# Kernel optimization log

Measured on AMD Instinct MI355X. Metric: run time of the kernel, lower is better.

The kernel has to match this reference:

```python
import math
import jax, jax.numpy as jnp
from jax import lax

D_MODEL = 2048
BATCH = 4
SEQ = 8192
DEPTH = 4
DEC_BATCH = 8
DEC_SEQ = 64
PAST_LEN = 4096

CHUNK = 64
N_MIXERS = 2
N_MLA = (DEPTH + 1) // 2
N_SSM = DEPTH // 2
N_HEADS = 16
QK_NOPE = 128
QK_ROPE = 64
QK_HEAD = QK_NOPE + QK_ROPE
V_HEAD = 128
Q_LORA = 512
KV_LORA = 256
ROPE_THETA = 10000.0
Q_BLOCK = 128
SSM_GROUP = 16
N_GROUPS = D_MODEL // SSM_GROUP
SSM_STATE = 64
SSM_BLOCK = CHUNK
DT_MIN = 0.001
DT_MAX = 0.1
D_FF = 5632
CONV_W = 3
EPS = 1e-6


def rms_norm(x, g):
    xf = x.astype(jnp.float32)
    y = xf * lax.rsqrt(jnp.mean(xf * xf, axis=-1, keepdims=True) + EPS)
    return (y * g.astype(jnp.float32)).astype(x.dtype)


def modulate(x, shift, scale):
    return x * (1 + scale[:, None, :]) + shift[:, None, :]


def rope(x, pos):
    half = QK_ROPE // 2
    inv = ROPE_THETA ** (-jnp.arange(half, dtype=jnp.float32) / half)
    ang = pos.astype(jnp.float32)[:, None] * inv[None, :]
    cos = jnp.cos(ang)[None, :, None, :]
    sin = jnp.sin(ang)[None, :, None, :]
    xf = x.astype(jnp.float32)
    x1, x2 = xf[..., :half], xf[..., half:]
    return jnp.concatenate([x1 * cos - x2 * sin, x1 * sin + x2 * cos], axis=-1).astype(x.dtype)


def chunk_causal_attention(q, k, v, q_pos, k_pos):
    scale = QK_HEAD ** -0.5
    k_chunk = k_pos // CHUNK

    def block(args):
        qb, pb = args
        s = jnp.einsum('bqhe,bkhe->bhqk', qb, k, preferred_element_type=jnp.float32) * scale
        allowed = k_chunk[None, :] <= (pb // CHUNK)[:, None]
        s = jnp.where(allowed[None, None], s, -jnp.inf)
        p = jax.nn.softmax(s, axis=-1).astype(v.dtype)
        return jnp.einsum('bhqk,bkhd->bqhd', p, v)

    B, Lq = q.shape[:2]
    if Lq <= Q_BLOCK:
        return block((q, q_pos))
    nb = Lq // Q_BLOCK
    qb = q.reshape(B, nb, Q_BLOCK, N_HEADS, QK_HEAD).transpose(1, 0, 2, 3, 4)
    pb = q_pos.reshape(nb, Q_BLOCK)
    o = lax.map(block, (qb, pb))
    return o.transpose(1, 0, 2, 3, 4).reshape(B, Lq, N_HEADS, V_HEAD)


def mla_keys_values(ckv, krope, w_ukv, g_kn, pos):
    B, L, _ = ckv.shape
    kv = (ckv @ w_ukv).reshape(B, L, N_HEADS, QK_NOPE + V_HEAD)
    k_nope, v = kv[..., :QK_NOPE], kv[..., QK_NOPE:]
    k_rope = jnp.broadcast_to(krope[:, :, None, :], (B, L, N_HEADS, QK_ROPE)).astype(k_nope.dtype)
    k = rms_norm(jnp.concatenate([k_nope, k_rope], axis=-1), g_kn)
    k = jnp.concatenate([k[..., :QK_NOPE], rope(k[..., QK_NOPE:], pos)], axis=-1)
    return k, v


def mla_mixer(h, past, i, prm):
    B, L, _ = h.shape
    P = 0 if past is None else past[0].shape[1]
    q_pos = P + jnp.arange(L, dtype=jnp.int32)
    q = rms_norm(h @ prm['mla_w_dq'][i], prm['mla_g_qa'][i]) @ prm['mla_w_uq'][i]
    q = rms_norm(q.reshape(B, L, N_HEADS, QK_HEAD), prm['mla_g_qn'][i])
    q = jnp.concatenate([q[..., :QK_NOPE], rope(q[..., QK_NOPE:], q_pos)], axis=-1)
    kv_a = h @ prm['mla_w_dkv'][i]
    ckv = rms_norm(kv_a[..., :KV_LORA], prm['mla_g_kva'][i])
    krope = kv_a[..., KV_LORA:]
    if past is None:
        ckv_all, krope_all = ckv, krope
    else:
        ckv_all = jnp.concatenate([past[0].astype(ckv.dtype), ckv], axis=1)
        krope_all = jnp.concatenate([past[1].astype(krope.dtype), krope], axis=1)
    k_pos = jnp.arange(P + L, dtype=jnp.int32)
    k, v = mla_keys_values(ckv_all, krope_all, prm['mla_w_ukv'][i], prm['mla_g_kn'][i], k_pos)
    o = chunk_causal_attention(q, k, v, q_pos, k_pos)
    out = o.reshape(B, L, N_HEADS * V_HEAD) @ prm['mla_w_o'][i]
    return out, ckv, krope


def linear_combine(left, right):
    a1, b1 = left
    a2, b2 = right
    return a1 * a2, a2 * b1 + b2


def s5_scan(u, h0, A_bar, B_bar, C):
    Bsz, L = u.shape[:2]
    blk = math.gcd(L, SSM_BLOCK)
    nb = L // blk
    ub = u.reshape(Bsz, nb, blk, N_GROUPS, SSM_GROUP).transpose(1, 0, 2, 3, 4)
    a = jnp.broadcast_to(A_bar[None, None], (1, blk, N_GROUPS, SSM_STATE))

    def step(h, u_blk):
        bu = jnp.einsum('blgp,gnp->blgn', u_blk.astype(jnp.complex64), B_bar)
        a_cum, x = lax.associative_scan(linear_combine, (a, bu), axis=1)
        x = x + a_cum * h[:, None]
        y = jnp.einsum('blgn,gpn->blgp', x, C).real
        return x[:, -1], y

    h_last, y = lax.scan(step, h0, ub)
    y = y.transpose(1, 0, 2, 3, 4).reshape(Bsz, L, N_GROUPS * SSM_GROUP)
    return y, h_last


def s5_mixer(h, past, i, prm):
    B, L, _ = h.shape
    A = lax.complex(prm['s5_a_re'][i].astype(jnp.float32), prm['s5_a_im'][i].astype(jnp.float32))
    dt = jnp.exp(prm['s5_log_dt'][i].astype(jnp.float32))[:, None]
    A_bar = jnp.exp(A * dt)
    Bc = lax.complex(prm['s5_b_re'][i].astype(jnp.float32), prm['s5_b_im'][i].astype(jnp.float32))
    B_bar = ((A_bar - 1) / A)[..., None] * Bc
    C = lax.complex(prm['s5_c_re'][i].astype(jnp.float32), prm['s5_c_im'][i].astype(jnp.float32))
    if past is None:
        h0 = jnp.zeros((B, N_GROUPS, SSM_STATE), jnp.complex64)
    else:
        h0 = lax.complex(past[0].astype(jnp.float32), past[1].astype(jnp.float32))
    u = h.astype(jnp.float32)
    y, h_last = s5_scan(u.reshape(B, L, N_GROUPS, SSM_GROUP), h0, A_bar, B_bar, C)
    y = y + prm['s5_d'][i].astype(jnp.float32) * u
    z = jax.nn.gelu(y).astype(h.dtype)
    out = (z @ prm['s5_w_glu'][i]) * jax.nn.sigmoid(z @ prm['s5_w_gate'][i])
    return out, h_last.real.astype(h.dtype), h_last.imag.astype(h.dtype)


def conv_ffn(h, past, l, prm):
    B, L, _ = h.shape
    g = h @ prm['ffn_w_gate'][l]
    if past is None:
        past = jnp.zeros((B, CONV_W - 1, D_FF), g.dtype)
    gp = jnp.concatenate([past.astype(g.dtype), g], axis=1)
    w = prm['ffn_conv_w'][l]
    gc = prm['ffn_conv_b'][l] + w[0] * gp[:, 0:L]
    for k in range(1, CONV_W):
        gc = gc + w[k] * gp[:, k:k + L]
    out = (jax.nn.silu(gc) * (h @ prm['ffn_w_up'][l])) @ prm['ffn_w_down'][l]
    return out, gp[:, L:]


def run_layer(l, x, c, mix_past, conv_past, prm):
    mod = jax.nn.silu(c) @ prm['w_mod'][l] + prm['b_mod'][l]
    sh_m, sc_m, gt_m, sh_f, sc_f, gt_f = jnp.split(mod, 6, axis=-1)
    h = modulate(rms_norm(x, prm['g_norm_mix'][l]), sh_m, sc_m)
    i = l // N_MIXERS
    if l % N_MIXERS == 0:
        out, s1, s2 = mla_mixer(h, mix_past, i, prm)
    else:
        out, s1, s2 = s5_mixer(h, mix_past, i, prm)
    x = x + gt_m[:, None, :] * out
    h = modulate(rms_norm(x, prm['g_norm_ffn'][l]), sh_f, sc_f)
    out, conv_new = conv_ffn(h, conv_past, l, prm)
    x = x + gt_f[:, None, :] * out
    return x, s1, s2, conv_new


def setup_inputs(seed: int = 0) -> dict:
    key = jax.random.key(seed)
    ks = iter(jax.random.split(key, 48))

    def nrm(shape, scale):
        return jax.random.normal(next(ks), shape, jnp.float32) * scale

    def gain(shape):
        return 1.0 + nrm(shape, 0.02)

    n_idx = jnp.arange(SSM_STATE, dtype=jnp.float32)
    inp = {}
    inp['x_prompt'] = nrm((BATCH, SEQ, D_MODEL), 1.0)
    inp['x_sample'] = nrm((DEC_BATCH, DEC_SEQ, D_MODEL), 1.0)
    inp['cache_mla_ckv'] = nrm((N_MLA, DEC_BATCH, PAST_LEN, KV_LORA), 1.0)
    inp['cache_mla_krope'] = nrm((N_MLA, DEC_BATCH, PAST_LEN, QK_ROPE), 1.0)
    inp['state_s5_re'] = nrm((N_SSM, DEC_BATCH, N_GROUPS, SSM_STATE), 0.1)
    inp['state_s5_im'] = nrm((N_SSM, DEC_BATCH, N_GROUPS, SSM_STATE), 0.1)
    inp['cache_ffn_conv'] = nrm((DEPTH, DEC_BATCH, CONV_W - 1, D_FF), 1.0)
    inp['c_prompt'] = nrm((BATCH, D_MODEL), 1.0)
    inp['c_sample'] = nrm((DEC_BATCH, D_MODEL), 1.0)
    inp['w_mod'] = nrm((DEPTH, D_MODEL, 6 * D_MODEL), 0.5 * D_MODEL ** -0.5)
    inp['b_mod'] = nrm((DEPTH, 6 * D_MODEL), 0.01)
    inp['g_norm_mix'] = gain((DEPTH, D_MODEL))
    inp['g_norm_ffn'] = gain((DEPTH, D_MODEL))
    inp['mla_w_dq'] = nrm((N_MLA, D_MODEL, Q_LORA), D_MODEL ** -0.5)
    inp['mla_g_qa'] = gain((N_MLA, Q_LORA))
    inp['mla_w_uq'] = nrm((N_MLA, Q_LORA, N_HEADS * QK_HEAD), Q_LORA ** -0.5)
    inp['mla_g_qn'] = gain((N_MLA, QK_HEAD))
    inp['mla_w_dkv'] = nrm((N_MLA, D_MODEL, KV_LORA + QK_ROPE), D_MODEL ** -0.5)
    inp['mla_g_kva'] = gain((N_MLA, KV_LORA))
    inp['mla_w_ukv'] = nrm((N_MLA, KV_LORA, N_HEADS * (QK_NOPE + V_HEAD)), KV_LORA ** -0.5)
    inp['mla_g_kn'] = gain((N_MLA, QK_HEAD))
    inp['mla_w_o'] = nrm((N_MLA, N_HEADS * V_HEAD, D_MODEL), (N_HEADS * V_HEAD) ** -0.5)
    inp['s5_a_re'] = -0.5 - jnp.abs(nrm((N_SSM, N_GROUPS, SSM_STATE), 0.01))
    inp['s5_a_im'] = math.pi * n_idx + nrm((N_SSM, N_GROUPS, SSM_STATE), 0.01)
    inp['s5_log_dt'] = jax.random.uniform(next(ks), (N_SSM, N_GROUPS), jnp.float32, math.log(DT_MIN), math.log(DT_MAX))
    inp['s5_b_re'] = nrm((N_SSM, N_GROUPS, SSM_STATE, SSM_GROUP), (2 * SSM_GROUP) ** -0.5)
    inp['s5_b_im'] = nrm((N_SSM, N_GROUPS, SSM_STATE, SSM_GROUP), (2 * SSM_GROUP) ** -0.5)
    inp['s5_c_re'] = nrm((N_SSM, N_GROUPS, SSM_GROUP, SSM_STATE), (2 * SSM_STATE) ** -0.5)
    inp['s5_c_im'] = nrm((N_SSM, N_GROUPS, SSM_GROUP, SSM_STATE), (2 * SSM_STATE) ** -0.5)
    inp['s5_d'] = nrm((N_SSM, D_MODEL), 1.0)
    inp['s5_w_glu'] = nrm((N_SSM, D_MODEL, D_MODEL), D_MODEL ** -0.5)
    inp['s5_w_gate'] = nrm((N_SSM, D_MODEL, D_MODEL), D_MODEL ** -0.5)
    inp['ffn_w_gate'] = nrm((DEPTH, D_MODEL, D_FF), D_MODEL ** -0.5)
    inp['ffn_w_up'] = nrm((DEPTH, D_MODEL, D_FF), D_MODEL ** -0.5)
    inp['ffn_conv_w'] = nrm((DEPTH, CONV_W, D_FF), CONV_W ** -0.5)
    inp['ffn_conv_b'] = nrm((DEPTH, D_FF), 0.01)
    inp['ffn_w_down'] = nrm((DEPTH, D_FF, D_MODEL), D_FF ** -0.5)
    return inp


# ... rest of the reference not shown
```

## Files before the change

### kernel.hip

```cpp
#include <hip/hip_runtime.h>
#include <cstdio>
#include <cstdint>

#ifndef MK_PER_PHASE
#define MK_PER_PHASE 0
#endif

#define LAS __attribute__((address_space(3)))
#define GAS __attribute__((address_space(1)))
typedef unsigned short bf16_t;
typedef short bf16x8 __attribute__((ext_vector_type(8)));
typedef short s16x4 __attribute__((ext_vector_type(4)));
typedef float f32x4 __attribute__((ext_vector_type(4)));
typedef float f32x2 __attribute__((ext_vector_type(2)));
typedef float f32x16 __attribute__((ext_vector_type(16)));
typedef unsigned u32x4 __attribute__((ext_vector_type(4)));
typedef unsigned u32x2 __attribute__((ext_vector_type(2)));

constexpr int DM = 2048, NPROMPT = 32768, NTOK = 33280, SEQ = 8192, DSEQ = 64, PAST = 4096, SKV = 4160, NKV = 66048, DFF = 5632;
constexpr int NH = 16, DQK = 192, QLORA = 512, KVLORA = 256;
constexpr int NSLOT = 12;
constexpr int NWAVES = 8;
constexpr float EPS = 1e-6f;
constexpr int NGRP = 128, NSUB = 2304;
// ... 27 lines not shown
constexpr size_t WS_QKVA = WS_KB;
constexpr size_t WS_G = WS_BIG;
constexpr size_t WS_HID = WS_BIG + 358 * MiB;
constexpr size_t WS_PART = WS_BIG + 716 * MiB;
constexpr size_t WS_PGU = WS_BIG + 764 * MiB;
constexpr size_t WS_UP = WS_BIG;
constexpr size_t WS_XLOC = WS_BIG + 216 * MiB;
constexpr size_t WS_END = WS_KB + 645 * MiB;
static_assert(WS_END <= 1536 * MiB, "workspace map");
static_assert(WS_HID + 358 * MiB <= WS_PART && WS_PART + 48 * MiB <= WS_PGU && WS_PGU + 48 * MiB <= WS_END && WS_XLOC + 144 * MiB <= WS_PART, "aliases");

constexpr int RING_BYTES = 131072;
constexpr int MISC_OFF = RING_BYTES;
constexpr int PAR_OFF = RING_BYTES + 1024 + 4096;
constexpr int LDS_BYTES = RING_BYTES + 1024 + 4096 + 2048;

#define RLX_AGENT __ATOMIC_RELAXED, __HIP_MEMORY_SCOPE_AGENT
#define LDS_WAIT() asm volatile("s_waitcnt lgkmcnt(0)" ::: "memory")
#define VM_WAIT() asm volatile("s_waitcnt vmcnt(0)" ::: "memory")

__device__ __forceinline__ unsigned cvt_pk_bf16(float lo, float hi) { unsigned r; asm volatile("v_cvt_pk_bf16_f32 %0, %1, %2" : "=v"(r) : "v"(lo), "v"(hi)); return r; }
__device__ __forceinline__ float bf_lo(unsigned w) { return __uint_as_float(w << 16); }
__device__ __forceinline__ float bf_hi(unsigned w) { return __uint_as_float(w & 0xffff0000u); }
__device__ __forceinline__ float bf1(bf16_t b) { return __uint_as_float(((unsigned)b) << 16); }
__device__ __forceinline__ float shx(float v, int m, int lane) { return __int_as_float(__builtin_amdgcn_ds_bpermute((lane ^ m) << 2, __float_as_int(v))); }
__device__ __forceinline__ float wave_sum(float v, int lane) {
#pragma unroll
    for (int o = 1; o < 64; o <<= 1) v += shx(v, o, lane);
    return v;
}
__device__ __forceinline__ float sum16(float v, int lane) {
#pragma unroll
    for (int o = 1; o < 16; o <<= 1) v += shx(v, o, lane);
    return v;
}
__device__ __forceinline__ int slot_of_row(int r) { return r < NPROMPT ? (r >> 13) : 4 + ((r - NPROMPT) >> 6); }
__device__ __forceinline__ float fast_sigmoid(float x) { return __builtin_amdgcn_rcpf(1.0f + __builtin_amdgcn_exp2f(-1.4426950408889634f * x)); }

#ifndef GEMM_SP2
#define GEMM_SP2 true
#endif
namespace pg8 {
constexpr int BM = 256, BK = 64, HALF = 128, HTB = HALF * BK * 2, STAGE_BYTES = 8 * HTB, NXCD = 8, WGM = 8;
__host__ __device__ __forceinline__ int lds_byte(int r, int c) { const int st = (r >> 4) * 2 + (c >> 5), rr = r & 15, cc = c & 31, ob = rr * 64 + cc * 2; return st * 1024 + (ob ^ (((ob >> 9) & 1) << 5)); }
__host__ __device__ __forceinline__ void stage_rc(int b, int& R, int& C) { const int st = b / 1024, sb = b % 1024, swz = sb ^ (((sb >> 9) & 1) << 5); R = (st >> 1) * 16 + swz / 64; C = (st & 1) * 32 + (swz % 64) / 2; }
__host__ __device__ __forceinline__ int perm32(int rho) { const int n = rho >> 4, i = rho & 15; return 8 * (i >> 2) + 4 * n + (i & 3); }

struct Unit { int pm, pn, ks; size_t koff; };
struct Gemm { const bf16_t* A; const bf16_t* Bt; int lda, ldb, K; size_t ksA, ksB, tsA, tsB; };
__device__ __forceinline__ Gemm gemm_rm(const bf16_t* A, const bf16_t* Bt, int lda, int ldb, int K) { return Gemm{A, Bt, lda, ldb, K, 128, 128, (size_t)512 * lda, (size_t)512 * ldb}; }
__device__ __forceinline__ size_t tiled_off(int row, int col, int nkt) { return (((size_t)(row >> 8) * nkt + (col >> 6)) * 256 + (row & 255)) * 64 + (col & 63); }

struct StaticOrder {
    int nM, nN, nwg, G, c, pnskip = 1 << 30, pnoff = 0;
    __device__ void init(int nM_, int nN_, int G_, int c_) { nM = nM_; nN = nN_; nwg = nM * nN; G = G_; c = c_; }
    __device__ bool next(int i, Unit& u) const {
        const long L = (long)i * G + c; if (L >= nwg) return false;
        int wgid = (int)L; { const int q = nwg / NXCD, r = nwg % NXCD, xcd = wgid % NXCD, off = wgid / NXCD; wgid = (xcd < r ? xcd * (q + 1) : r * (q + 1) + (xcd - r) * q) + off; }
        const int nig = WGM * nN, gid = wgid / nig, fm = gid * WGM, gsz = (nM - fm) < WGM ? (nM - fm) : WGM;
        u.pm = fm + ((wgid % nig) % gsz); { const int p_ = (wgid % nig) / gsz; u.pn = p_ + pnoff + (p_ >= pnskip ? 1 : 0); } u.ks = 0; u.koff = 0; return true;
    }
};
struct SplitOrder {
    int c, nN, nsplit; size_t kbytes;
    __device__ bool next(int i, Unit& u) const { if (i > 0 || c >= 2 * nN * nsplit) return false; const int ks = c % nsplit, t = c / nsplit; u.pm = 128 + t / nN; u.pn = t % nN; u.ks = ks; u.koff = ks * kbytes; return true; }
};
struct GroupOrder {
    int G, c;
    __device__ bool next(int i, Unit& u) const { const int L = i * G + c; if (L >= NGRP * 9) return false; const int g = L < NGRP * 8 ? L >> 3 : L - NGRP * 8, p = L < NGRP * 8 ? (L & 7) : 8;
        u.pm = 9 * g + p; u.pn = g; u.ks = 0; u.koff = 0; return true; }
};

template <class Epi, class Sched, bool ALIGN_EPI, bool SP2 = GEMM_SP2>
__device__ __forceinline__ void gemm_phase(LAS unsigned char* lds, const Gemm g, const Sched& S, const Epi& E, const int tid) {
    const int wid = __builtin_amdgcn_readfirstlane(tid >> 6), lane = tid & 63, wr = wid >> 2, wc = wid & 3, fr = lane & 15, fq = lane >> 4;
    const int K = g.K, nt = K / BK;
    unsigned voffA[2], voffB[2];
#pragma unroll
    for (int i = 0; i < 2; ++i) { int R, C; stage_rc(tid * 16 + i * 8192, R, C); const int Rb = Epi::PERM ? ((R & ~31) + perm32(R & 31)) : R;
        const int Ra = Epi::PERMA ? ((R & ~63) + ((R & 15) << 2) + ((R >> 4) & 3)) : R;
        voffA[i] = (unsigned)(Ra * g.lda + C) * 2u; voffB[i] = (unsigned)(Rb * g.ldb + C) * 2u; }
    const size_t kstepA = g.ksA, kstepB = g.ksB;
    const size_t hstepA = (size_t)HALF * g.lda * 2, hstepB = (size_t)HALF * g.ldb * 2;
    const size_t tstepA = g.tsA, tstepB = g.tsB;
    const unsigned ldsw = (unsigned)wid * 1024u;
    const int aoff = lds_byte(wr * 64 + fr, fq * 8), boff = lds_byte(wc * 32 + fr, fq * 8);
#define PG8_SA(b, h) (((b) * 2 + (h)) * HTB)
#define PG8_SB(b, h) ((4 + (b) * 2 + (h)) * HTB)
#define PG8_STAGE(bufoff, gbase, voff) do { _Pragma("unroll") for (int _i = 0; _i < 2; ++_i) \
        __builtin_amdgcn_global_load_lds((const unsigned*)((const char*)(gbase) + (voff)[_i]), (LAS unsigned*)(lds + (bufoff) + ldsw + _i * 8192), 16, 0, 0); } while (0)
#define PG8_LDA(dst, b, h) do { _Pragma("unroll") for (int m = 0; m < 4; ++m) _Pragma("unroll") for (int k = 0; k < 2; ++k) dst[m][k] = *(const LAS bf16x8*)(lds + PG8_SA(b, h) + aoff + m * 2048 + k * 1024); } while (0)
#define PG8_LDB(dst, b, h) do { _Pragma("unroll") for (int n = 0; n < 2; ++n) _Pragma("unroll") for (int k = 0; k < 2; ++k) dst[n][k] = *(const LAS bf16x8*)(lds + PG8_SB(b, h) + boff + n * 2048 + k * 1024); } while (0)
#define PG8_MMA(ai, bj, At, Bt) do { __builtin_amdgcn_s_setprio(1); _Pragma("unroll") for (int m = 0; m < 4; ++m) _Pragma("unroll") for (int n = 0; n < 2; ++n) _Pragma("unroll") for (int k = 0; k < 2; ++k) \
        acc[ai][bj][m][n] = __builtin_amdgcn_mfma_f32_16x16x32_bf16(Bt[n][k], At[m][k], acc[ai][bj][m][n], 0, 0, 0); __builtin_amdgcn_s_setprio(0); } while (0)
#define PG8_WAIT_V(n) asm volatile("s_waitcnt vmcnt(" #n ")" ::: "memory")
#define PG8_WAIT_L(n) asm volatile("s_waitcnt lgkmcnt(" #n ")" ::: "memory")
#define PG8_WAIT_VP(n) do { if constexpr (Epi::NPRE == 0) { PG8_WAIT_V(n); } else { static_assert(Epi::NPRE == 1 && n == 8, "counts"); if (pf) PG8_WAIT_V(9); else PG8_WAIT_V(8); } } while (0)
#define PG8_BAR __builtin_amdgcn_s_barrier()
#define PG8_SCHED __builtin_amdgcn_sched_barrier(0)
    Unit cur, nxt; int ui = 0;
    if (!S.next(0, cur)) return;
    f32x4 acc[2][2][4][2];
#pragma unroll
    for (int a = 0; a < 2; ++a)
#pragma unroll
        for (int b = 0; b < 2; ++b)
#pragma unroll
            for (int m = 0; m < 4; ++m)
#pragma unroll
                for (int n = 0; n < 2; ++n) acc[a][b][m][n] = (f32x4){0.f, 0.f, 0.f, 0.f};
    bf16x8 At[4][2], B0[2][2], B1[2][2];
    const char* cA = (const char*)g.A + (size_t)cur.pm * tstepA + cur.koff; const char* cB = (const char*)g.Bt + (size_t)cur.pn * tstepB + cur.koff;
    if constexpr (SP2) {
// ... 92 lines not shown
            for (int m = 0; m < 4; ++m) { float* rowp = C + (size_t)(row0 + ai * HALF + m * 16) * ldc + col0;
#pragma unroll
                for (int bj = 0; bj < 2; ++bj)
#pragma unroll
                    for (int n = 0; n < 2; ++n) *(f32x4*)(rowp + bj * HALF + n * 16) = acc[ai][bj][m][n]; }
    }
};
__device__ __forceinline__ u32x4 pack8(const f32x4& v0, const f32x4& v1) { u32x4 w; w.x = cvt_pk_bf16(v0[0], v0[1]); w.y = cvt_pk_bf16(v0[2], v0[3]); w.z = cvt_pk_bf16(v1[0], v1[1]); w.w = cvt_pk_bf16(v1[2], v1[3]); return w; }
struct EpiBf16 {
    static constexpr int NPRE = 0; static constexpr bool PERMA = false;
    static constexpr bool PERM = true;
    bf16_t* O; int ldc; const float* rs;
    __device__ __forceinline__ void operator()(const Acc& acc, const Unit& u, int wr, int wc, int fr, int fq) const {
        const int row0 = u.pm * BM + wr * 64 + fr, col0 = u.pn * BM + wc * 32 + 8 * fq;
        float sc[2][4];
#pragma unroll
        for (int ai = 0; ai < 2; ++ai)
#pragma unroll
            for (int m = 0; m < 4; ++m) sc[ai][m] = rs[row0 + ai * HALF + m * 16];
#pragma unroll
        for (int ai = 0; ai < 2; ++ai)
#pragma unroll
            for (int m = 0; m < 4; ++m) { bf16_t* rowp = O + (size_t)(row0 + ai * HALF + m * 16) * ldc + col0;
#pragma unroll
                for (int bj = 0; bj < 2; ++bj) *(u32x4*)(rowp + bj * HALF) = pack8(acc[ai][bj][m][0] * sc[ai][m], acc[ai][bj][m][1] * sc[ai][m]); }
    }
};
struct EpiA1 {
    static constexpr int NPRE = 0; static constexpr bool PERMA = false;
    static constexpr bool PERM = true;
    float* C; bf16_t* Q; float* stat;
    __device__ __forceinline__ void operator()(const Acc& acc, const Unit& u, int wr, int wc, int fr, int fq) const {
        const int lane = fr + 16 * fq;
        const int row0 = u.pm * BM + wr * 64 + fr, col0 = u.pn * BM + wc * 32 + 8 * fq;
        if (u.pn < 2) {
#pragma unroll
            for (int ai = 0; ai < 2; ++ai)
#pragma unroll
                for (int m = 0; m < 4; ++m) { const int row = row0 + ai * HALF + m * 16; float ss = 0.f;
#pragma unroll
                    for (int bj = 0; bj < 2; ++bj) { const f32x4 a = acc[ai][bj][m][0], b = acc[ai][bj][m][1];
                        *(u32x4*)(Q + (size_t)row * QLORA + col0 + bj * HALF) = pack8(a, b);
                        ss += ((a[0] * a[0] + a[1] * a[1]) + (a[2] * a[2] + a[3] * a[3])) + ((b[0] * b[0] + b[1] * b[1]) + (b[2] * b[2] + b[3] * b[3])); }
                    ss += shx(ss, 16, lane); ss += shx(ss, 32, lane);
                    if (fq == 0) stat[(size_t)row * 8 + u.pn * 4 + wc] = ss; }
        } else {
#pragma unroll
            for (int ai = 0; ai < 2; ++ai)
#pragma unroll
                for (int m = 0; m < 4; ++m) { float* rowp = C + (size_t)(row0 + ai * HALF + m * 16) * 1024 + col0;
#pragma unroll
                    for (int bj = 0; bj < 2; ++bj) { *(f32x4*)(rowp + bj * HALF) = acc[ai][bj][m][0]; *(f32x4*)(rowp + bj * HALF + 4) = acc[ai][bj][m][1]; } }
        }
    }
};
struct EpiCkv {
    static constexpr int NPRE = 0; static constexpr bool PERMA = false;
    static constexpr bool PERM = true;
    bf16_t* ckvb; float* ckvo; const float* gkva; LAS float* scr;
    __device__ __forceinline__ void operator()(const Acc& acc, const Unit& u, int wr, int wc, int fr, int fq) const {
        const int lane = fr + 16 * fq, c0 = wc * 32 + 8 * fq;
#pragma unroll
        for (int ai = 0; ai < 2; ++ai)
#pragma unroll
            for (int m = 0; m < 4; ++m) { float ss = 0.f;
#pragma unroll
                for (int bj = 0; bj < 2; ++bj) { const f32x4 a = acc[ai][bj][m][0], b = acc[ai][bj][m][1]; ss += ((a[0] * a[0] + a[1] * a[1]) + (a[2] * a[2] + a[3] * a[3])) + ((b[0] * b[0] + b[1] * b[1]) + (b[2] * b[2] + b[3] * b[3])); }
                ss += shx(ss, 16, lane); ss += shx(ss, 32, lane);
                if (fq == 0) scr[(ai * HALF + wr * 64 + m * 16 + fr) * 4 + wc] = ss; }
        asm volatile("s_waitcnt lgkmcnt(0)\n\ts_barrier" ::: "memory");
        float rk[2][4];
#pragma unroll
        for (int ai = 0; ai < 2; ++ai)
#pragma unroll
            for (int m = 0; m < 4; ++m) { const f32x4 sp = *(const LAS f32x4*)(scr + (ai * HALF + wr * 64 + m * 16 + fr) * 4); rk[ai][m] = 1.0f / sqrtf(((sp[0] + sp[1]) + (sp[2] + sp[3])) * (1.0f / KVLORA) + EPS); }
#pragma unroll
        for (int bj = 0; bj < 2; ++bj) { const f32x4 g0 = *(const f32x4*)(gkva + bj * HALF + c0), g1 = *(const f32x4*)(gkva + bj * HALF + c0 + 4);
#pragma unroll
            for (int ai = 0; ai < 2; ++ai)
#pragma unroll
                for (int m = 0; m < 4; ++m) { const unsigned off = (unsigned)((u.pm * BM + ai * HALF + wr * 64 + m * 16 + fr) * KVLORA + c0 + bj * HALF);
                    const f32x4 a = acc[ai][bj][m][0] * rk[ai][m] * g0, b = acc[ai][bj][m][1] * rk[ai][m] * g1;
                    *(f32x4*)(ckvo + off) = a; *(f32x4*)(ckvo + off + 4) = b; *(u32x4*)(ckvb + off) = pack8(a, b); }
            asm volatile("" ::: "memory"); }
    }
};
struct EpiKV {
    static constexpr int NPRE = 0; static constexpr bool PERMA = false;
    static constexpr bool PERM = true;
    bf16_t* KV; const float* krss; const float* R; const float* gkn; LAS float* scr;
    __device__ __forceinline__ void operator()(const Acc& acc, const Unit& u, int wr, int wc, int fr, int fq) const {
        const int lane = fr + 16 * fq;
#pragma unroll
        for (int ai = 0; ai < 2; ++ai)
#pragma unroll
            for (int m = 0; m < 4; ++m) { const f32x4 a = acc[ai][0][m][0], b = acc[ai][0][m][1];
                float s = (a[0] * a[0] + a[1] * a[1]) + (a[2] * a[2] + a[3] * a[3]) + (b[0] * b[0] + b[1] * b[1]) + (b[2] * b[2] + b[3] * b[3]);
                s += shx(s, 16, lane); s += shx(s, 32, lane);
                if (fq == 0) scr[(ai * HALF + wr * 64 + m * 16 + fr) * 4 + wc] = s; }
        const int row0 = u.pm * BM + wr * 64 + fr;
        bf16_t* base = KV + (size_t)row0 * 5120 + u.pn * 320;
        const f32x4 g0 = *(const f32x4*)(gkn + wc * 32 + 8 * fq), g1 = *(const f32x4*)(gkn + wc * 32 + 8 * fq + 4);
        float kr[2][4]; f32x4 rv[2][4];
#pragma unroll
        for (int ai = 0; ai < 2; ++ai)
#pragma unroll
            for (int m = 0; m < 4; ++m) { const size_t row = (size_t)(row0 + ai * HALF + m * 16); kr[ai][m] = krss[row]; rv[ai][m] = *(const f32x4*)(R + row * 64 + wc * 16 + 4 * fq); }
        asm volatile("s_waitcnt lgkmcnt(0)\n\ts_barrier" ::: "memory");
#pragma unroll
        for (int ai = 0; ai < 2; ++ai)
#pragma unroll
            for (int m = 0; m < 4; ++m) { const int rl = ai * HALF + m * 16;
                const f32x4 sp = *(const LAS f32x4*)(scr + (rl + wr * 64 + fr) * 4);
                const float r = 1.0f / sqrtf(((sp[0] + sp[1]) + (sp[2] + sp[3]) + kr[ai][m]) * (1.0f / 192.0f) + EPS);
                bf16_t* rowp = base + (size_t)rl * 5120;
                *(u32x4*)(rowp + wc * 32 + 8 * fq) = pack8(acc[ai][0][m][0] * g0 * r, acc[ai][0][m][1] * g1 * r);
                *(u32x4*)(rowp + 192 + wc * 32 + 8 * fq) = pack8(acc[ai][1][m][0], acc[ai][1][m][1]);
                const f32x4 rr = rv[ai][m] * r;
                u32x2 w; w.x = cvt_pk_bf16(rr[0], rr[1]); w.y = cvt_pk_bf16(rr[2], rr[3]);
                *(u32x2*)(rowp + 128 + wc * 16 + 4 * fq) = w; }
    }
};
struct EpiResid {
    static constexpr int NPRE = 0; static constexpr bool PERMA = false;
    static constexpr bool PERM = true;
    const float* xin32; float* xout32; bf16_t* xb; const float* gate; int inf32, outf32;
    __device__ __forceinline__ void operator()(const Acc& acc, const Unit& u, int wr, int wc, int fr, int fq) const {
        const int col0 = u.pn * BM + wc * 32 + 8 * fq;
#pragma unroll
        for (int ai = 0; ai < 2; ++ai) {
            const int rbase = u.pm * BM + ai * HALF + wr * 64; const float* gp = gate + (size_t)slot_of_row(rbase) * 12288 + col0;
            const size_t off0 = (size_t)(rbase + fr) * DM + col0;
            f32x4 xi[4][2][2];
            if (inf32) {
#pragma unroll
                for (int m = 0; m < 4; ++m)
#pragma unroll
// ... 670 lines not shown
                r -= 2 * I_MLA_;
                if (r < 2 * I_S5_) { const int i = r / I_S5_; r -= i * I_S5_; bf16_t* wb = (bf16_t*)(ws + WS_S5 + i * WSZ_S5);
                    if (r < I_GL_) { transpose_item(args.in[I_WGLU] + (size_t)i * DM * DM, DM, DM, wb, 0, 1, scr, r, lane); continue; } r -= I_GL_;
                    transpose_item(args.in[I_WSG] + (size_t)i * DM * DM, DM, DM, wb, 0, 2, scr, r, lane); continue; }
                r -= 2 * I_S5_;
                { const int l = r / I_FFN_; r -= l * I_FFN_; unsigned char* wb = ws + WS_FFN + l * WSZ_FFN;
                    if (r < I_FG_) { transpose_item(args.in[I_FG] + (size_t)l * DM * DFF, DM, DFF, (bf16_t*)wb, 0, 1, scr, r, lane); continue; } r -= I_FG_;
                    if (r < I_FG_) { transpose_item(args.in[I_FU] + (size_t)l * DM * DFF, DM, DFF, (bf16_t*)wb, 0, 2, scr, r, lane); continue; } r -= I_FG_;
                    transpose_item(args.in[I_FD] + (size_t)l * DFF * DM, DFF, DM, (bf16_t*)(wb + 2 * WSZ_FF1), 0, 3, scr, r, lane, -0.6931471805599453f); }
            }
            for (int i = 0; i < 2; ++i) { u32x4* z = (u32x4*)(ws + WS_MLA + i * WSZ_MLA + (size_t)832 * DM * 2);
                for (int e = gw * 64 + lane; e < 192 * DM * 2 / 16; e += NGW * 64) z[e] = (u32x4){0u, 0u, 0u, 0u}; }
        }
    }
#endif
    PH_END

    for (int l = 0; l < 4; ++l) {
        const int li = l >> 1;
#define modl (MOD + (size_t)l * NSLOT * 12288)

#define NCOL(jj) (8 * lane + 512 * ((jj) >> 1) + 4 * ((jj) & 1))
#define NORM_STORE(V, ROW, RR16) do { \
                _Pragma("unroll") for (int j = 0; j < 4; ++j) { const f32x4 h0 = V[2 * j] * rstd * mul[2 * j] + add[2 * j], h1 = V[2 * j + 1] * rstd * mul[2 * j + 1] + add[2 * j + 1]; const u32x4 w = pg8::pack8(h0, h1); \
                    if (MODE_ == 0) *(u32x4*)(Hb + (size_t)(ROW) * DM + 8 * lane + 512 * j) = w; \
                    else { const int c = ((ROW) >> 4); *(u32x4*)(UP + ((size_t)((lane >> 1) + 32 * j) * NSUB + c) * 384 + (RR16) * 16 + 8 * (lane & 1)) = w; } } } while (0)
#define NORM_STAGE(V, RR16) do { \
                _Pragma("unroll") for (int j = 0; j < 4; ++j) { const f32x4 h0 = V[2 * j] * rstd * mul[2 * j] + add[2 * j], h1 = V[2 * j + 1] * rstd * mul[2 * j + 1] + add[2 * j + 1]; \
                    *(LAS u32x4*)(lds + wave * 16384 + ((RR16) & 3) * 4096 + 16 * lane + 1024 * j) = pg8::pack8(h0, h1); } } while (0)
#define NORM_FLUSH(RR4) do { asm volatile("s_waitcnt lgkmcnt(0)" ::: "memory"); const int t_ = lane >> 4, gl_ = (lane >> 1) & 7, h_ = lane & 1; \
                _Pragma("unroll") for (int i_ = 0; i_ < 16; ++i_) { const int g_ = 8 * i_ + gl_; const u32x4 w_ = *(const LAS u32x4*)(lds + wave * 16384 + t_ * 4096 + g_ * 32 + h_ * 16); \
                    *(u32x4*)(UP + ((size_t)g_ * NSUB + gw) * 384 + ((RR4) + t_) * 16 + 8 * h_) = w_; } \
                asm volatile("s_waitcnt lgkmcnt(0)" ::: "memory"); } while (0)
#define NORM_LOADP(MULADD_SLOT, GAIN, SHOFF, SCOFF) \
            f32x4 mul[8], add[8]; \
            _Pragma("unroll") for (int jj = 0; jj < 8; ++jj) { const int col = NCOL(jj); const f32x4 gg = *(const f32x4*)((GAIN) + col); const f32x4 scv = *(const f32x4*)(modl + (MULADD_SLOT) * 12288 + (SCOFF) + col); \
                add[jj] = *(const f32x4*)(modl + (MULADD_SLOT) * 12288 + (SHOFF) + col); mul[jj] = gg * (scv + 1.0f); }
#define LD8_BF16(V0, V1, P) do { const u32x4 w_ = *(const u32x4*)(P); V0 = (f32x4){bf_lo(w_[0]), bf_hi(w_[0]), bf_lo(w_[1]), bf_hi(w_[1])}; V1 = (f32x4){bf_lo(w_[2]), bf_hi(w_[2]), bf_lo(w_[3]), bf_hi(w_[3])}; } while (0)
#define NORM_ROWS(P32, S32, GAIN, SHOFF, SCOFF, MODE, NPART, PGATE, PMODE) do { constexpr int MODE_ = MODE; \
        { const int row0 = gw * 16; const int slot = slot_of_row(row0); \
            NORM_LOADP(slot, GAIN, SHOFF, SCOFF) \
            for (int rr = 0; rr < 16; rr += 2) { \
                f32x4 va[8], vb[8]; float sa = 0.f, sb = 0.f; \
                if (P32) { const float* xs = args.in[I_XP] + (size_t)(row0 + rr) * DM; \
                    _Pragma("unroll") for (int jj = 0; jj < 8; ++jj) { va[jj] = *(const f32x4*)(xs + NCOL(jj)); vb[jj] = *(const f32x4*)(xs + DM + NCOL(jj)); } } \
                else { const bf16_t* xh = XBs + (size_t)(row0 + rr) * DM + 8 * lane; \
                    _Pragma("unroll") for (int j = 0; j < 4; ++j) { LD8_BF16(va[2 * j], va[2 * j + 1], xh + 512 * j); LD8_BF16(vb[2 * j], vb[2 * j + 1], xh + DM + 512 * j); } } \
                _Pragma("unroll") for (int jj = 0; jj < 8; ++jj) { sa += (va[jj].x * va[jj].x + va[jj].y * va[jj].y) + (va[jj].z * va[jj].z + va[jj].w * va[jj].w); sb += (vb[jj].x * vb[jj].x + vb[jj].y * vb[jj].y) + (vb[jj].z * vb[jj].z + vb[jj].w * vb[jj].w); } \
                _Pragma("unroll") for (int o_ = 1; o_ < 64; o_ <<= 1) { sa += shx(sa, o_, lane); sb += shx(sb, o_, lane); } \
                { const float rstd = 1.0f / sqrtf(sa * (1.0f / DM) + EPS); if (MODE_ == 1) NORM_STAGE(va, rr); else NORM_STORE(va, row0 + rr, rr); } \
                { const float rstd = 1.0f / sqrtf(sb * (1.0f / DM) + EPS); if (MODE_ == 1) NORM_STAGE(vb, rr + 1); else NORM_STORE(vb, row0 + rr + 1, rr + 1); } \
                if (MODE_ == 1 && (rr & 2)) NORM_FLUSH(rr & ~3); } } \
        if (gw < 512) { const int row = NPROMPT + gw; const int slot = 4 + (gw >> 6); const int np_ = (NPART); \
            f32x4 v[8]; float ss = 0.f; \
            if (S32) { _Pragma("unroll") for (int jj = 0; jj < 8; ++jj) v[jj] = *(const f32x4*)(args.in[I_XS] + (size_t)gw * DM + NCOL(jj)); } \
            else { const bf16_t* xh = XBs + (size_t)row * DM + 8 * lane; _Pragma("unroll") for (int j = 0; j < 4; ++j) LD8_BF16(v[2 * j], v[2 * j + 1], xh + 512 * j); } \
            if (np_ > 0) { const int pm_ = (PMODE); \
                _Pragma("unroll") for (int jj = 0; jj < 8; ++jj) { f32x4 sp = (f32x4){0.f, 0.f, 0.f, 0.f}; const int col = NCOL(jj); \
                    if (pm_ == 0) { for (int ks = 0; ks < np_; ++ks) sp += *(const f32x4*)(PART + ((size_t)ks * 512 + gw) * DM + col); } \
                    else { f32x4 sg = (f32x4){0.f, 0.f, 0.f, 0.f}; \
                        for (int ks = 0; ks < np_; ++ks) { const float* pp = PART + ((size_t)ks * 512 + gw) * 4096 + (col >> 7) * 256 + (col & 127); sp += *(const f32x4*)pp; sg += *(const f32x4*)(pp + 128); } \
                        _Pragma("unroll") for (int e = 0; e < 4; ++e) sp[e] *= fast_sigmoid(sg[e]); } \
                    v[jj] += *(const f32x4*)((PGATE) + (size_t)slot * 12288 + col) * sp; } \
                _Pragma("unroll") for (int j = 0; j < 4; ++j) { *(u32x4*)(XBs + (size_t)row * DM + 8 * lane + 512 * j) = pg8::pack8(v[2 * j], v[2 * j + 1]); \
                    LD8_BF16(v[2 * j], v[2 * j + 1], XBs + (size_t)row * DM + 8 * lane + 512 * j); } }     \
            _Pragma("unroll") for (int jj = 0; jj < 8; ++jj) ss += (v[jj].x * v[jj].x + v[jj].y * v[jj].y) + (v[jj].z * v[jj].z + v[jj].w * v[jj].w); \
            const float rstd = 1.0f / sqrtf(wave_sum(ss, lane) * (1.0f / DM) + EPS); \
            NORM_LOADP(slot, GAIN, SHOFF, SCOFF) \
            NORM_STORE(v, row, row & 15); } } while (0)
#define PREV_GATE_F (MOD + (size_t)(l - 1) * NSLOT * 12288 + 10240)

        if ((l & 1) == 0) {
#define wb (ws + WS_MLA + li * WSZ_MLA)
            PH_BEGIN
#ifndef NO_A0
            NORM_ROWS(l == 0, l == 0, args.in[I_GMIX] + l * DM, 0, 2048, 0, (l > 0 ? 11 : 0), PREV_GATE_F, 0);
#endif
            PH_END
            PH_BEGIN
#ifndef NO_A1
            { pg8::Gemm g = pg8::gemm_rm(Hb, (const bf16_t*)wb, DM, DM, DM); pg8::StaticOrder S; S.init(128, 3, G, bx); S.pnskip = 2; pg8::EpiA1 E{QKVA, QA, STATQ};
              pg8::gemm_phase<pg8::EpiA1, pg8::StaticOrder, true>(lds, g, S, E, tid); }
            { pg8::Gemm g = pg8::gemm_rm(Hb, (const bf16_t*)wb, DM, DM, DM); pg8::StaticOrder S; S.init(128, 1, G, (G > 128) ? (bx + 128) % G : bx); S.pnoff = 2;
              pg8::EpiCkv E{CKV, out + O_CKVP + (size_t)li * NPROMPT * KVLORA, args.in[I_GKVA] + li * KVLORA, (LAS float*)(lds + MISC_OFF + 1024)};
              pg8::gemm_phase<pg8::EpiCkv, pg8::StaticOrder, true>(lds, g, S, E, tid); }
            { pg8::Gemm g = pg8::gemm_rm(Hb, (const bf16_t*)wb, DM, DM, 512); pg8::SplitOrder S{bx, 4, 4, (size_t)1024}; pg8::EpiPartial E{PART, 1024};
              pg8::gemm_phase<pg8::EpiPartial, pg8::SplitOrder, true>(lds, g, S, E, tid); }
#endif
            PH_END
            PH_BEGIN
#ifndef NO_A2
            {
                const float* gqa = args.in[I_GQA] + li * QLORA; const float* gkva = args.in[I_GKVA] + li * KVLORA; const float* gkn = args.in[I_GKN] + li * DQK;
                for (int it = gw; it < NTOK + 8 * PAST; it += NGW) {
                    int kvrow, pos; f32x4 kr = (f32x4){0.f, 0.f, 0.f, 0.f};
                    if (it < NTOK) {
                        const int row = it;
                        f32x4 v[4];
                        const bool pr = row < NPROMPT;
                        if (pr) { const float* src = QKVA + (size_t)row * 1024;
                            v[0] = v[1] = (f32x4){0.f, 0.f, 0.f, 0.f};
                            v[2] = v[0]; v[3] = *(const f32x4*)(src + 4 * lane + 768); }
                        else { const float* src = PART + (size_t)(row - NPROMPT) * 1024;
#pragma unroll
                            for (int j = 0; j < 4; ++j) v[j] = (*(const f32x4*)(src + 4 * lane + 256 * j) + *(const f32x4*)(src + 512 * 1024 + 4 * lane + 256 * j)) + (*(const f32x4*)(src + 2 * 512 * 1024 + 4 * lane + 256 * j) + *(const f32x4*)(src + 3 * 512 * 1024 + 4 * lane + 256 * j)); }
                        float sq = 0.f, sk = 0.f;
#pragma unroll
                        for (int j = 0; j < 2; ++j) sq += (v[j].x * v[j].x + v[j].y * v[j].y) + (v[j].z * v[j].z + v[j].w * v[j].w);
                        if (pr) sq = lane < 8 ? STATQ[(size_t)row * 8 + lane] : 0.f;
                        sk = (v[2].x * v[2].x + v[2].y * v[2].y) + (v[2].z * v[2].z + v[2].w * v[2].w);
                        const float rq = 1.0f / sqrtf(wave_sum(sq, lane) * (1.0f / QLORA) + EPS), rk = 1.0f / sqrtf(wave_sum(sk, lane) * (1.0f / KVLORA) + EPS);
                        if (!pr) {
#pragma unroll
                            for (int j = 0; j < 2; ++j) { const f32x4 h = v[j] * rq; u32x2 w; w.x = cvt_pk_bf16(h.x, h.y); w.y = cvt_pk_bf16(h.z, h.w);
                                *(u32x2*)(QA + (size_t)row * QLORA + 4 * lane + 256 * j) = w; } }
                        if (lane == 0) RSTDQ[row] = pr ? rq : 1.0f;
                        const f32x4 gk = *(const f32x4*)(gkva + 4 * lane); const f32x4 ck = v[2] * rk * gk;
                        int t;
                        if (row < NPROMPT) { kvrow = row; t = row & (SEQ - 1); pos = t; const int b = row >> 13;
                            if (lane < 16) *(f32x4*)(out + O_KRP + ((size_t)(li * 4 + b) * SEQ + t) * 64 + 4 * lane) = v[3]; }
                        else { const int r2 = row - NPROMPT, b = r2 >> 6; t = r2 & 63; kvrow = NPROMPT + b * SKV + PAST + t; pos = PAST + t;
                            *(f32x4*)(out + O_CKVS + ((size_t)(li * 8 + b) * DSEQ + t) * KVLORA + 4 * lane) = ck;
                            if (lane < 16) *(f32x4*)(out + O_KRS + ((size_t)(li * 8 + b) * DSEQ + t) * 64 + 4 * lane) = v[3]; }
                        if (!pr) { u32x2 w; w.x = cvt_pk_bf16(ck.x, ck.y); w.y = cvt_pk_bf16(ck.z, ck.w); *(u32x2*)(CKV + (size_t)kvrow * KVLORA + 4 * lane) = w; }
                        kr = v[3];
                    } else {
                        const int c2 = it - NTOK, b = c2 >> 12, p = c2 & (PAST - 1); kvrow = NPROMPT + b * SKV + p; pos = p;
                        const f32x4 ck = *(const f32x4*)(args.in[I_CCKV] + ((size_t)(li * 8 + b) * PAST + p) * KVLORA + 4 * lane);
                        u32x2 w; w.x = cvt_pk_bf16(ck.x, ck.y); w.y = cvt_pk_bf16(ck.z, ck.w); *(u32x2*)(CKV + (size_t)kvrow * KVLORA + 4 * lane) = w;
                        if (lane < 16) kr = *(const f32x4*)(args.in[I_CKR] + ((size_t)(li * 8 + b) * PAST + p) * 64 + 4 * lane);
                    }
                    float ssk = (lane < 16) ? (kr.x * kr.x + kr.y * kr.y) + (kr.z * kr.z + kr.w * kr.w) : 0.f;
                    ssk = sum16(ssk, lane);
                    const f32x4 gr = (lane < 16) ? *(const f32x4*)(gkn + 128 + 4 * lane) : (f32x4){0.f, 0.f, 0.f, 0.f};
                    const f32x4 kg = kr * gr;
                    f32x4 other; other.x = shx(kg.x, 8, lane); other.y = shx(kg.y, 8, lane); other.z = shx(kg.z, 8, lane); other.w = shx(kg.w, 8, lane);
                    if (lane < 16) {
                        const int jb = 4 * (lane & 7); f32x4 o;
#pragma unroll
                        for (int e = 0; e < 4; ++e) { const f32x2 cs = *(const f32x2*)(ROPE + ((size_t)pos * 32 + jb + e) * 2); const float c = cs.x, s = cs.y;
                            o[e] = (lane < 8) ? kg[e] * c - other[e] * s : other[e] * s + kg[e] * c; }
                        *(f32x4*)(Rr + (size_t)kvrow * 64 + 4 * lane) = o;
                        if (lane == 0) KRSS[kvrow] = ssk;
                    }
                }
            }
#endif
            PH_END
            PH_BEGIN
#ifndef NO_A3
            { pg8::Gemm g = pg8::gemm_rm(QA, (const bf16_t*)(wb + WSZ_DQKV), QLORA, QLORA, QLORA); pg8::StaticOrder S; S.init(NTOK / 256, 12, G, bx); pg8::EpiBf16 E{Qb, 3072, RSTDQ};
              pg8::gemm_phase<pg8::EpiBf16, pg8::StaticOrder, true>(lds, g, S, E, tid); }
            { pg8::Gemm g = pg8::gemm_rm(CKV, (const bf16_t*)(wb + WSZ_DQKV + WSZ_UQ), KVLORA, KVLORA, KVLORA); pg8::StaticOrder S; S.init(NKV / 256, 16, G, (G % 8 == 0 && G > 64) ? (bx + 32) % G : bx);     pg8::EpiKV E{KB, KRSS, Rr, args.in[I_GKN] + li * DQK, (LAS float*)(lds + MISC_OFF + 1024)};
              pg8::gemm_phase<pg8::EpiKV, pg8::StaticOrder, true>(lds, g, S, E, tid); }
#endif
            PH_END
            PH_BEGIN
#ifndef NO_A5
            {
                bool fx_ok;
                { float gq = 0.f, gk = 0.f;
                  for (int e = lane; e < DQK; e += 64) { gq = fmaxf(gq, fabsf(args.in[I_GQN][li * DQK + e])); gk = fmaxf(gk, fabsf(args.in[I_GKN][li * DQK + e])); }
#pragma unroll
                  for (int o_ = 1; o_ < 64; o_ <<= 1) { gq = fmaxf(gq, shx(gq, o_, lane)); gk = fmaxf(gk, shx(gk, o_, lane)); }
                  fx_ok = __builtin_amdgcn_readfirstlane(__float_as_int(gq * gk * (1.4427f * 13.8564f * 1.03f))) < __float_as_int(60.0f); }
                const int nun = ((vcu & 1) == 0) ? 9 : 8;
                for (int un = 0; un < nun; ++un) {
                    const bf16_t* q_; const bf16_t* k_; const bf16_t* v_; bf16_t* o_; int NT_, NTr_, nv_, wq_, pos0_, rev_;
                    if (un < 8) { const int x = vcu >> 5, i = vcu & 31; const int bh = x * 8 + (un >> 1) * 2 + (un & 1), b = bh >> 4, h = bh & 15; const int qb = (un & 1) == 0 ? i : ((un >> 1) < 2 ? 31 - (i ^ 1) : 31 - i);     const size_t qrow = (size_t)b * SEQ + 256 * qb;
                        q_ = Qb + qrow * 3072 + h * DQK; k_ = KB + (size_t)b * SEQ * 5120 + h * 320; v_ = k_ + 192; o_ = Hb + qrow * DM + h * 128;
                        NT_ = 4 * (qb + 1); NTr_ = NT_; nv_ = 4 * qb + (wave >> 1) + 1; wq_ = wave; pos0_ = 256 * qb; rev_ = un & 1; }
                    else { const int su = vcu >> 1, b = su >> 4, h = su & 15; const size_t qrow = NPROMPT + (size_t)b * DSEQ, kvr = NPROMPT + (size_t)b * SKV;
                        q_ = Qb + qrow * 3072 + h * DQK; k_ = KB + kvr * 5120 + h * 320; v_ = k_ + 192; o_ = Hb + qrow * DM + h * 128;
                        NT_ = 66; NTr_ = 65; nv_ = wave < 2 ? 65 : 0; wq_ = wave & 1; pos0_ = PAST; rev_ = 0; }
                    if (fx_ok) att::attn_unit<true>(q_, k_, v_, o_, NT_, NTr_, nv_, wq_, rev_, (LAS char*)lds, tid, args.in[I_GQN] + li * DQK, ROPE, pos0_);
                    else att::attn_unit<false>(q_, k_, v_, o_, NT_, NTr_, nv_, wq_, rev_, (LAS char*)lds, tid, args.in[I_GQN] + li * DQK, ROPE, pos0_);
                }
// ... 180 lines not shown
```

Before: 14.59 ms.

## Drop fused CKV-norm GEMM epilogue; normalise KV latent in row pass, batch partial loads

Removes the dedicated EpiCkv GEMM pass that RMS-normalised the KV latent inside the GEMM epilogue with an LDS reduction and barrier. The A1 GEMM now covers all four N tiles, writing raw fp32 latent to QKVA, and the later per-row pass normalises it and writes both fp32 output and bf16 CKV for prompt rows. Separately, the sample-row norm macro now issues all partial-sum, gate and x loads up front before consuming them, to get more memory-level parallelism. The trade is extra fp32 round-trip traffic through QKVA for the latent columns in exchange for a simpler GEMM schedule without the skip/offset logic and epilogue barrier.

```diff
diff --git a/kernel.hip b/kernel.hip
--- a/kernel.hip
+++ b/kernel.hip
@@ -103,13 +103,13 @@
 __device__ __forceinline__ size_t tiled_off(int row, int col, int nkt) { return (((size_t)(row >> 8) * nkt + (col >> 6)) * 256 + (row & 255)) * 64 + (col & 63); }
 
 struct StaticOrder {
-    int nM, nN, nwg, G, c, pnskip = 1 << 30, pnoff = 0;
+    int nM, nN, nwg, G, c;
     __device__ void init(int nM_, int nN_, int G_, int c_) { nM = nM_; nN = nN_; nwg = nM * nN; G = G_; c = c_; }
     __device__ bool next(int i, Unit& u) const {
         const long L = (long)i * G + c; if (L >= nwg) return false;
         int wgid = (int)L; { const int q = nwg / NXCD, r = nwg % NXCD, xcd = wgid % NXCD, off = wgid / NXCD; wgid = (xcd < r ? xcd * (q + 1) : r * (q + 1) + (xcd - r) * q) + off; }
         const int nig = WGM * nN, gid = wgid / nig, fm = gid * WGM, gsz = (nM - fm) < WGM ? (nM - fm) : WGM;
-        u.pm = fm + ((wgid % nig) % gsz); { const int p_ = (wgid % nig) / gsz; u.pn = p_ + pnoff + (p_ >= pnskip ? 1 : 0); } u.ks = 0; u.koff = 0; return true;
+        u.pm = fm + ((wgid % nig) % gsz); u.pn = (wgid % nig) / gsz; u.ks = 0; u.koff = 0; return true;
     }
 };
 struct SplitOrder {
@@ -308,37 +308,6 @@
 #pragma unroll
                     for (int bj = 0; bj < 2; ++bj) { *(f32x4*)(rowp + bj * HALF) = acc[ai][bj][m][0]; *(f32x4*)(rowp + bj * HALF + 4) = acc[ai][bj][m][1]; } }
         }
-    }
-};
-struct EpiCkv {
-    static constexpr int NPRE = 0; static constexpr bool PERMA = false;
-    static constexpr bool PERM = true;
-    bf16_t* ckvb; float* ckvo; const float* gkva; LAS float* scr;
-    __device__ __forceinline__ void operator()(const Acc& acc, const Unit& u, int wr, int wc, int fr, int fq) const {
-        const int lane = fr + 16 * fq, c0 = wc * 32 + 8 * fq;
-#pragma unroll
-        for (int ai = 0; ai < 2; ++ai)
-#pragma unroll
-            for (int m = 0; m < 4; ++m) { float ss = 0.f;
-#pragma unroll
-                for (int bj = 0; bj < 2; ++bj) { const f32x4 a = acc[ai][bj][m][0], b = acc[ai][bj][m][1]; ss += ((a[0] * a[0] + a[1] * a[1]) + (a[2] * a[2] + a[3] * a[3])) + ((b[0] * b[0] + b[1] * b[1]) + (b[2] * b[2] + b[3] * b[3])); }
-                ss += shx(ss, 16, lane); ss += shx(ss, 32, lane);
-                if (fq == 0) scr[(ai * HALF + wr * 64 + m * 16 + fr) * 4 + wc] = ss; }
-        asm volatile("s_waitcnt lgkmcnt(0)\n\ts_barrier" ::: "memory");
-        float rk[2][4];
-#pragma unroll
-        for (int ai = 0; ai < 2; ++ai)
-#pragma unroll
-            for (int m = 0; m < 4; ++m) { const f32x4 sp = *(const LAS f32x4*)(scr + (ai * HALF + wr * 64 + m * 16 + fr) * 4); rk[ai][m] = 1.0f / sqrtf(((sp[0] + sp[1]) + (sp[2] + sp[3])) * (1.0f / KVLORA) + EPS); }
-#pragma unroll
-        for (int bj = 0; bj < 2; ++bj) { const f32x4 g0 = *(const f32x4*)(gkva + bj * HALF + c0), g1 = *(const f32x4*)(gkva + bj * HALF + c0 + 4);
-#pragma unroll
-            for (int ai = 0; ai < 2; ++ai)
-#pragma unroll
-                for (int m = 0; m < 4; ++m) { const unsigned off = (unsigned)((u.pm * BM + ai * HALF + wr * 64 + m * 16 + fr) * KVLORA + c0 + bj * HALF);
-                    const f32x4 a = acc[ai][bj][m][0] * rk[ai][m] * g0, b = acc[ai][bj][m][1] * rk[ai][m] * g1;
-                    *(f32x4*)(ckvo + off) = a; *(f32x4*)(ckvo + off + 4) = b; *(u32x4*)(ckvb + off) = pack8(a, b); }
-            asm volatile("" ::: "memory"); }
     }
 };
 struct EpiKV {
@@ -1115,18 +1084,27 @@
                 { const float rstd = 1.0f / sqrtf(sb * (1.0f / DM) + EPS); if (MODE_ == 1) NORM_STAGE(vb, rr + 1); else NORM_STORE(vb, row0 + rr + 1, rr + 1); } \
                 if (MODE_ == 1 && (rr & 2)) NORM_FLUSH(rr & ~3); } } \
         if (gw < 512) { const int row = NPROMPT + gw; const int slot = 4 + (gw >> 6); const int np_ = (NPART); \
+              \
             f32x4 v[8]; float ss = 0.f; \
             if (S32) { _Pragma("unroll") for (int jj = 0; jj < 8; ++jj) v[jj] = *(const f32x4*)(args.in[I_XS] + (size_t)gw * DM + NCOL(jj)); } \
-            else { const bf16_t* xh = XBs + (size_t)row * DM + 8 * lane; _Pragma("unroll") for (int j = 0; j < 4; ++j) LD8_BF16(v[2 * j], v[2 * j + 1], xh + 512 * j); } \
+            else { const bf16_t* xh = XBs + (size_t)row * DM + 8 * lane; u32x4 xr_[4]; _Pragma("unroll") for (int j = 0; j < 4; ++j) xr_[j] = *(const u32x4*)(xh + 512 * j); asm volatile("" ::: "memory"); \
+                _Pragma("unroll") for (int j = 0; j < 4; ++j) { v[2 * j] = (f32x4){bf_lo(xr_[j][0]), bf_hi(xr_[j][0]), bf_lo(xr_[j][1]), bf_hi(xr_[j][1])}; v[2 * j + 1] = (f32x4){bf_lo(xr_[j][2]), bf_hi(xr_[j][2]), bf_lo(xr_[j][3]), bf_hi(xr_[j][3])}; } } \
             if (np_ > 0) { const int pm_ = (PMODE); \
-                _Pragma("unroll") for (int jj = 0; jj < 8; ++jj) { f32x4 sp = (f32x4){0.f, 0.f, 0.f, 0.f}; const int col = NCOL(jj); \
-                    if (pm_ == 0) { for (int ks = 0; ks < np_; ++ks) sp += *(const f32x4*)(PART + ((size_t)ks * 512 + gw) * DM + col); } \
-                    else { f32x4 sg = (f32x4){0.f, 0.f, 0.f, 0.f}; \
-                        for (int ks = 0; ks < np_; ++ks) { const float* pp = PART + ((size_t)ks * 512 + gw) * 4096 + (col >> 7) * 256 + (col & 127); sp += *(const f32x4*)pp; sg += *(const f32x4*)(pp + 128); } \
-                        _Pragma("unroll") for (int e = 0; e < 4; ++e) sp[e] *= fast_sigmoid(sg[e]); } \
-                    v[jj] += *(const f32x4*)((PGATE) + (size_t)slot * 12288 + col) * sp; } \
-                _Pragma("unroll") for (int j = 0; j < 4; ++j) { *(u32x4*)(XBs + (size_t)row * DM + 8 * lane + 512 * j) = pg8::pack8(v[2 * j], v[2 * j + 1]); \
-                    LD8_BF16(v[2 * j], v[2 * j + 1], XBs + (size_t)row * DM + 8 * lane + 512 * j); } }     \
+                f32x4 sp[8]; _Pragma("unroll") for (int jj = 0; jj < 8; ++jj) sp[jj] = (f32x4){0.f, 0.f, 0.f, 0.f}; \
+                if (pm_ == 0) { \
+                    for (int ks = 0; ks < np_; ++ks) { f32x4 t_[8]; _Pragma("unroll") for (int jj = 0; jj < 8; ++jj) t_[jj] = *(const f32x4*)(PART + ((size_t)ks * 512 + gw) * DM + NCOL(jj)); asm volatile("" ::: "memory"); \
+                        _Pragma("unroll") for (int jj = 0; jj < 8; ++jj) sp[jj] += t_[jj]; } \
+                } else { \
+                    _Pragma("unroll") for (int h_ = 0; h_ < 2; ++h_) { f32x4 sg[4]; _Pragma("unroll") for (int q = 0; q < 4; ++q) sg[q] = (f32x4){0.f, 0.f, 0.f, 0.f}; \
+                        for (int ks = 0; ks < np_; ++ks) { f32x4 t_[4], u_[4]; \
+                            _Pragma("unroll") for (int q = 0; q < 4; ++q) { const int col = NCOL(4 * h_ + q); const float* pp = PART + ((size_t)ks * 512 + gw) * 4096 + (col >> 7) * 256 + (col & 127); t_[q] = *(const f32x4*)pp; u_[q] = *(const f32x4*)(pp + 128); } \
+                            asm volatile("" ::: "memory"); \
+                            _Pragma("unroll") for (int q = 0; q < 4; ++q) { sp[4 * h_ + q] += t_[q]; sg[q] += u_[q]; } } \
+                        _Pragma("unroll") for (int q = 0; q < 4; ++q) _Pragma("unroll") for (int e = 0; e < 4; ++e) sp[4 * h_ + q][e] *= fast_sigmoid(sg[q][e]); } } \
+                { f32x4 gt_[8]; _Pragma("unroll") for (int jj = 0; jj < 8; ++jj) gt_[jj] = *(const f32x4*)((PGATE) + (size_t)slot * 12288 + NCOL(jj)); asm volatile("" ::: "memory"); \
+                  _Pragma("unroll") for (int jj = 0; jj < 8; ++jj) v[jj] += gt_[jj] * sp[jj]; } \
+                _Pragma("unroll") for (int j = 0; j < 4; ++j) { const u32x4 w_ = pg8::pack8(v[2 * j], v[2 * j + 1]); *(u32x4*)(XBs + (size_t)row * DM + 8 * lane + 512 * j) = w_;     \
+                    v[2 * j] = (f32x4){bf_lo(w_[0]), bf_hi(w_[0]), bf_lo(w_[1]), bf_hi(w_[1])}; v[2 * j + 1] = (f32x4){bf_lo(w_[2]), bf_hi(w_[2]), bf_lo(w_[3]), bf_hi(w_[3])}; } } \
             _Pragma("unroll") for (int jj = 0; jj < 8; ++jj) ss += (v[jj].x * v[jj].x + v[jj].y * v[jj].y) + (v[jj].z * v[jj].z + v[jj].w * v[jj].w); \
             const float rstd = 1.0f / sqrtf(wave_sum(ss, lane) * (1.0f / DM) + EPS); \
             NORM_LOADP(slot, GAIN, SHOFF, SCOFF) \
@@ -1142,11 +1120,8 @@
             PH_END
             PH_BEGIN
 #ifndef NO_A1
-            { pg8::Gemm g = pg8::gemm_rm(Hb, (const bf16_t*)wb, DM, DM, DM); pg8::StaticOrder S; S.init(128, 3, G, bx); S.pnskip = 2; pg8::EpiA1 E{QKVA, QA, STATQ};
+            { pg8::Gemm g = pg8::gemm_rm(Hb, (const bf16_t*)wb, DM, DM, DM); pg8::StaticOrder S; S.init(128, 4, G, bx); pg8::EpiA1 E{QKVA, QA, STATQ};
               pg8::gemm_phase<pg8::EpiA1, pg8::StaticOrder, true>(lds, g, S, E, tid); }
-            { pg8::Gemm g = pg8::gemm_rm(Hb, (const bf16_t*)wb, DM, DM, DM); pg8::StaticOrder S; S.init(128, 1, G, (G > 128) ? (bx + 128) % G : bx); S.pnoff = 2;
-              pg8::EpiCkv E{CKV, out + O_CKVP + (size_t)li * NPROMPT * KVLORA, args.in[I_GKVA] + li * KVLORA, (LAS float*)(lds + MISC_OFF + 1024)};
-              pg8::gemm_phase<pg8::EpiCkv, pg8::StaticOrder, true>(lds, g, S, E, tid); }
             { pg8::Gemm g = pg8::gemm_rm(Hb, (const bf16_t*)wb, DM, DM, 512); pg8::SplitOrder S{bx, 4, 4, (size_t)1024}; pg8::EpiPartial E{PART, 1024};
               pg8::gemm_phase<pg8::EpiPartial, pg8::SplitOrder, true>(lds, g, S, E, tid); }
 #endif
@@ -1163,7 +1138,8 @@
                         const bool pr = row < NPROMPT;
                         if (pr) { const float* src = QKVA + (size_t)row * 1024;
                             v[0] = v[1] = (f32x4){0.f, 0.f, 0.f, 0.f};
-                            v[2] = v[0]; v[3] = *(const f32x4*)(src + 4 * lane + 768); }
+#pragma unroll
+                            for (int j = 2; j < 4; ++j) v[j] = *(const f32x4*)(src + 4 * lane + 256 * j); }
                         else { const float* src = PART + (size_t)(row - NPROMPT) * 1024;
 #pragma unroll
                             for (int j = 0; j < 4; ++j) v[j] = (*(const f32x4*)(src + 4 * lane + 256 * j) + *(const f32x4*)(src + 512 * 1024 + 4 * lane + 256 * j)) + (*(const f32x4*)(src + 2 * 512 * 1024 + 4 * lane + 256 * j) + *(const f32x4*)(src + 3 * 512 * 1024 + 4 * lane + 256 * j)); }
@@ -1181,11 +1157,12 @@
                         const f32x4 gk = *(const f32x4*)(gkva + 4 * lane); const f32x4 ck = v[2] * rk * gk;
                         int t;
                         if (row < NPROMPT) { kvrow = row; t = row & (SEQ - 1); pos = t; const int b = row >> 13;
+                            *(f32x4*)(out + O_CKVP + ((size_t)(li * 4 + b) * SEQ + t) * KVLORA + 4 * lane) = ck;
                             if (lane < 16) *(f32x4*)(out + O_KRP + ((size_t)(li * 4 + b) * SEQ + t) * 64 + 4 * lane) = v[3]; }
                         else { const int r2 = row - NPROMPT, b = r2 >> 6; t = r2 & 63; kvrow = NPROMPT + b * SKV + PAST + t; pos = PAST + t;
                             *(f32x4*)(out + O_CKVS + ((size_t)(li * 8 + b) * DSEQ + t) * KVLORA + 4 * lane) = ck;
                             if (lane < 16) *(f32x4*)(out + O_KRS + ((size_t)(li * 8 + b) * DSEQ + t) * 64 + 4 * lane) = v[3]; }
-                        if (!pr) { u32x2 w; w.x = cvt_pk_bf16(ck.x, ck.y); w.y = cvt_pk_bf16(ck.z, ck.w); *(u32x2*)(CKV + (size_t)kvrow * KVLORA + 4 * lane) = w; }
+                        u32x2 w; w.x = cvt_pk_bf16(ck.x, ck.y); w.y = cvt_pk_bf16(ck.z, ck.w); *(u32x2*)(CKV + (size_t)kvrow * KVLORA + 4 * lane) = w;
                         kr = v[3];
                     } else {
                         const int c2 = it - NTOK, b = c2 >> 12, p = c2 & (PAST - 1); kvrow = NPROMPT + b * SKV + p; pos = p;
```

Result: no change. 14.48 ms (-0.7%).
